# Optimization experiments

Hardware: AMD Instinct MI355X
Metric: run time of the kernel (lower is better)

Reference implementation:

```python
import jax, jax.numpy as jnp
from jax import lax

D_MODEL = 4096
BATCH = 4
SEQ = 2048
DEPTH = 2

PLE_DIM = 256
N_BRANCHES = 3
BRANCH_WIDTH = D_MODEL // 2
GMLP_CHUNK = 128
GMLP_GROUPS = 8
SWA_HEAD_DIM = 64
SWA_Q_HEADS = BRANCH_WIDTH // SWA_HEAD_DIM
SWA_KV_HEADS = 4
SWA_WINDOW = 128
SWA_BLOCK = 128
ROT_DIM = SWA_HEAD_DIM // 4
ROPE_THETA = 500000.0
MLSTM_HEADS = 4
MLSTM_V_DIM = BRANCH_WIDTH // MLSTM_HEADS
MLSTM_QK_DIM = MLSTM_V_DIM // 2
MLSTM_CHUNK = 64
GATE_SOFTCAP = 15.0
NORM_EPS = 1e-6
NEG_INF = -1e30

SPLIT_SIZES = (
    BRANCH_WIDTH, BRANCH_WIDTH, BRANCH_WIDTH,
    SWA_Q_HEADS * SWA_HEAD_DIM, SWA_KV_HEADS * SWA_HEAD_DIM,
    SWA_KV_HEADS * SWA_HEAD_DIM, BRANCH_WIDTH,
    MLSTM_HEADS * MLSTM_QK_DIM, MLSTM_HEADS * MLSTM_QK_DIM,
    MLSTM_HEADS * MLSTM_V_DIM, MLSTM_HEADS, MLSTM_HEADS,
    BRANCH_WIDTH, BRANCH_WIDTH,
    N_BRANCHES * D_MODEL,
)
N_IN = sum(SPLIT_SIZES)


def rms_norm(x, g):
    xf = x.astype(jnp.float32)
    y = xf * lax.rsqrt(jnp.mean(xf * xf, axis=-1, keepdims=True) + NORM_EPS)
    return (y * g.astype(jnp.float32)).astype(x.dtype)


def layer_norm(x, g, b):
    xf = x.astype(jnp.float32)
    mu = jnp.mean(xf, axis=-1, keepdims=True)
    var = jnp.mean(jnp.square(xf - mu), axis=-1, keepdims=True)
    y = (xf - mu) * lax.rsqrt(var + NORM_EPS)
    return (y * g.astype(jnp.float32) + b.astype(jnp.float32)).astype(x.dtype)


def softcap(z):
    return GATE_SOFTCAP * jnp.tanh(z / GATE_SOFTCAP)


def apply_partial_rope(t, cos, sin):
    half = ROT_DIM // 2
    t1 = t[..., :half].astype(jnp.float32)
    t2 = t[..., half:ROT_DIM].astype(jnp.float32)
    rot = jnp.concatenate([t1 * cos - t2 * sin, t2 * cos + t1 * sin], axis=-1).astype(t.dtype)
    return jnp.concatenate([rot, t[..., ROT_DIM:]], axis=-1)


def gmlp_branch(u, v, ln_g, ln_b, ws, bs):
    B, S, W = v.shape
    nc = S // GMLP_CHUNK
    u = jax.nn.gelu(u, approximate=False)
    v = layer_norm(jax.nn.gelu(v, approximate=False), ln_g, ln_b)
    vg = v.reshape(B, nc, GMLP_CHUNK, GMLP_GROUPS, W // GMLP_GROUPS)
    w_causal = jnp.tril(ws)
    mixed = jnp.einsum('gts,bnsgc->bntgc', w_causal, vg) + bs.T[None, None, :, :, None]
    return u * mixed.reshape(B, S, W)


def swa_branch(q, k, v, sinks, cos, sin):
    B, S, _ = q.shape
    G = SWA_Q_HEADS // SWA_KV_HEADS
    nb = S // SWA_BLOCK
    q = apply_partial_rope(q.reshape(B, S, SWA_Q_HEADS, SWA_HEAD_DIM), cos, sin)
    k = apply_partial_rope(k.reshape(B, S, SWA_KV_HEADS, SWA_HEAD_DIM), cos, sin)
    v = v.reshape(B, S, SWA_KV_HEADS, SWA_HEAD_DIM)
    qb = q.reshape(B, nb, SWA_BLOCK, SWA_KV_HEADS, G, SWA_HEAD_DIM)

    def band(t):
        tp = jnp.pad(t, ((0, 0), (SWA_BLOCK, 0), (0, 0), (0, 0)))
        tp = tp.reshape(B, nb + 1, SWA_BLOCK, SWA_KV_HEADS, SWA_HEAD_DIM)
        return jnp.concatenate([tp[:, :-1], tp[:, 1:]], axis=2)

    kb, vb = band(k), band(v)
    s = jnp.einsum('bnqhgd,bnkhd->bnhgqk', qb, kb).astype(jnp.float32) * (SWA_HEAD_DIM ** -0.5)
    qi = jnp.arange(SWA_BLOCK)[:, None]
    kj = jnp.arange(2 * SWA_BLOCK)[None, :]
    diff = qi + SWA_BLOCK - kj
    local = (diff >= 0) & (diff < SWA_WINDOW)
    not_pad = (jnp.arange(nb)[:, None, None] > 0) | (kj >= SWA_BLOCK)[None]
    mask = local[None] & not_pad
    s = jnp.where(mask[None, :, None, None], s, NEG_INF)
    sink = sinks.astype(jnp.float32).reshape(SWA_KV_HEADS, G)[None, None, :, :, None, None]
    sink = jnp.broadcast_to(sink, s.shape[:-1] + (1,))
    probs = jax.nn.softmax(jnp.concatenate([s, sink], axis=-1), axis=-1)[..., :-1]
    o = jnp.einsum('bnhgqk,bnkhd->bnqhgd', probs.astype(v.dtype), vb)
    return o.reshape(B, S, SWA_Q_HEADS * SWA_HEAD_DIM)


def mlstm_chunkwise(q, k, v, ig, lf):
    B, S, H, dk = q.shape
    dv = v.shape[-1]
    L = MLSTM_CHUNK
    nc = S // L

    def to_chunks(t):
        if t.ndim == 4:
            return t.reshape(B, nc, L, H, t.shape[-1]).transpose(1, 0, 3, 2, 4)
        return t.reshape(B, nc, L, H).transpose(1, 0, 3, 2)

    causal = jnp.tril(jnp.ones((L, L), dtype=bool))

    def step(carry, xs):
        C, n, m = carry
        qc, kc, vc, ic, fc = xs
        b = jnp.cumsum(fc, axis=-1)
        log_d = b[..., :, None] - b[..., None, :] + ic[..., None, :]
        log_d = jnp.where(causal, log_d, NEG_INF)
        m_inter = b + m[..., None]
        m_t = jnp.maximum(m_inter, jnp.max(log_d, axis=-1))
        s = jnp.einsum('bhqd,bhkd->bhqk', qc, kc) * jnp.exp(log_d - m_t[..., None])
        a = jnp.exp(m_inter - m_t)
        num = jnp.einsum('bhqk,bhkv->bhqv', s, vc) + a[..., None] * jnp.einsum('bhqd,bhdv->bhqv', qc, C)
        den = jnp.sum(s, axis=-1) + a * jnp.einsum('bhqd,bhd->bhq', qc, n)
        h = num / jnp.maximum(jnp.abs(den), jnp.exp(-m_t))[..., None]
        g = b[..., -1]
        w_log = g[..., None] - b + ic
        m_new = jnp.maximum(g + m, jnp.max(w_log, axis=-1))
        w = jnp.exp(w_log - m_new[..., None])
        decay = jnp.exp(g + m - m_new)
        C = decay[..., None, None] * C + jnp.einsum('bhl,bhld,bhlv->bhdv', w, kc, vc)
        n = decay[..., None] * n + jnp.einsum('bhl,bhld->bhd', w, kc)
        return (C, n, m_new), h

    init = (jnp.zeros((B, H, dk, dv), jnp.float32), jnp.zeros((B, H, dk), jnp.float32),
            jnp.zeros((B, H), jnp.float32))
    _, hs = lax.scan(step, init, (to_chunks(q), to_chunks(k), to_chunks(v), to_chunks(ig), to_chunks(lf)))
    return hs.transpose(1, 0, 3, 2, 4).reshape(B, S, H, dv)


def mlstm_branch(q, k, v, i_pre, f_pre, o_pre, ib, fb, norm_g):
    B, S, _ = q.shape
    qf = q.reshape(B, S, MLSTM_HEADS, MLSTM_QK_DIM).astype(jnp.float32) * (MLSTM_QK_DIM ** -0.5)
    kf = k.reshape(B, S, MLSTM_HEADS, MLSTM_QK_DIM).astype(jnp.float32)
    vf = v.reshape(B, S, MLSTM_HEADS, MLSTM_V_DIM).astype(jnp.float32)
    ig = softcap(i_pre.astype(jnp.float32) + ib.astype(jnp.float32))
    lf = jax.nn.log_sigmoid(softcap(f_pre.astype(jnp.float32) + fb.astype(jnp.float32)))
    h = mlstm_chunkwise(qf, kf, vf, ig, lf)
    h = h * lax.rsqrt(jnp.mean(h * h, axis=-1, keepdims=True) + NORM_EPS)
    h = h.reshape(B, S, MLSTM_HEADS * MLSTM_V_DIM) * norm_g.astype(jnp.float32)
    return h.astype(o_pre.dtype) * jax.nn.sigmoid(o_pre)


def split_columns(proj):
    idx, acc = [], 0
    for sz in SPLIT_SIZES[:-1]:
        acc += sz
        idx.append(acc)
    return jnp.split(proj, idx, axis=-1)


def hybrid_layer(x, p_l, cos, sin, norm_pre, w_in, gmlp_ln_g, gmlp_ln_b, gmlp_ws, gmlp_bs,
                 attn_sinks, mlstm_ib, mlstm_fb, mlstm_norm_g, w_branch, w_out, norm_post,
                 ple_proj, ple_norm, ple_gate):
    B, S, D = x.shape
    h = rms_norm(x, norm_pre)
    proj = jnp.einsum('bsd,dn->bsn', h, w_in)
    (a_u, a_v, a_z, b_q, b_k, b_v, b_z,
     c_q, c_k, c_v, c_i, c_f, c_o, c_z, gates) = split_columns(proj)
    y_a = gmlp_branch(a_u, a_v, gmlp_ln_g, gmlp_ln_b, gmlp_ws, gmlp_bs) * jax.nn.silu(a_z)
    y_b = swa_branch(b_q, b_k, b_v, attn_sinks, cos, sin) * jax.nn.silu(b_z)
    y_c = mlstm_branch(c_q, c_k, c_v, c_i, c_f, c_o, mlstm_ib, mlstm_fb, mlstm_norm_g) * jax.nn.silu(c_z)
    ys = jnp.stack([y_a, y_b, y_c], axis=2)
    br = jnp.einsum('bsjc,jcd->bsjd', ys, w_branch)
    g = jax.nn.sigmoid(gates.reshape(B, S, N_BRANCHES, D))
    mixed = jnp.sum(g * br, axis=2)
    x = x + rms_norm(jnp.einsum('bsd,de->bse', mixed, w_out), norm_post)
    e = rms_norm(jnp.einsum('bsp,pd->bsd', p_l, ple_proj), ple_norm)
    x = x + jax.nn.sigmoid(jnp.einsum('bsd,de->bse', x, ple_gate)) * e
    return x


def setup_inputs(seed: int = 0) -> dict:
    key = jax.random.key(seed)
    ks = jax.random.split(key, 20)

    def nrm(k, shape, scale):
        return jax.random.normal(k, shape, jnp.float32) * scale

    x = nrm(ks[0], (BATCH, SEQ, D_MODEL), 1.0)
    p = nrm(ks[1], (DEPTH, BATCH, SEQ, PLE_DIM), 1.0)
    start = jax.random.randint(ks[2], (BATCH, 1), 0, 4096, dtype=jnp.int32)
    positions = start + jnp.arange(SEQ, dtype=jnp.int32)[None, :]
    norm_pre = 1.0 + nrm(ks[3], (DEPTH, D_MODEL), 0.05)
    w_in = nrm(ks[4], (DEPTH, D_MODEL, N_IN), D_MODEL ** -0.5)
    gmlp_ln_g = 1.0 + nrm(ks[5], (DEPTH, BRANCH_WIDTH), 0.05)
    gmlp_ln_b = nrm(ks[6], (DEPTH, BRANCH_WIDTH), 0.02)
    gmlp_ws = nrm(ks[7], (DEPTH, GMLP_GROUPS, GMLP_CHUNK, GMLP_CHUNK), GMLP_CHUNK ** -0.5)
    gmlp_bs = 1.0 + nrm(ks[8], (DEPTH, GMLP_GROUPS, GMLP_CHUNK), 0.05)
    attn_sinks = nrm(ks[9], (DEPTH, SWA_Q_HEADS), 0.5)
    mlstm_ib = nrm(ks[10], (DEPTH, MLSTM_HEADS), 0.1)
    mlstm_fb = jnp.linspace(3.0, 6.0, MLSTM_HEADS, dtype=jnp.float32)[None, :] + nrm(ks[11], (DEPTH, MLSTM_HEADS), 0.1)
# ... rest of the reference not shown
```

## Files before the change

### kernel.hip

```cpp
#include <hip/hip_runtime.h>
#include <cstdio>
#include <cstdint>

#define LAS __attribute__((address_space(3)))
#define GAS __attribute__((address_space(1)))
typedef unsigned short bf16_t;
typedef short bf16x8 __attribute__((ext_vector_type(8)));
typedef float f32x4 __attribute__((ext_vector_type(4)));
typedef float f32x2 __attribute__((ext_vector_type(2)));
typedef unsigned u32x4 __attribute__((ext_vector_type(4)));
typedef unsigned u32x2 __attribute__((ext_vector_type(2)));

typedef GAS float gfloat; typedef GAS bf16_t gbf16; typedef GAS int gint; typedef GAS char gchar; typedef GAS unsigned char guchar; typedef GAS unsigned gunsigned;
typedef GAS f32x4 gf32x4; typedef GAS f32x2 gf32x2; typedef GAS u32x4 gu32x4; typedef GAS u32x2 gu32x2;
constexpr int M_ROWS = 8192, SEQ = 2048, DM = 4096, BW = 2048, NLAYER = 2;
constexpr int N_IN = 31240, IF_COL = 14848;
constexpr int NT_IN = 123;
constexpr int N_IN_T = NT_IN * 256;
constexpr float NORM_EPS = 1e-6f;

__device__ __forceinline__ unsigned cvt_pk_bf16(float lo, float hi) { unsigned r; asm("v_cvt_pk_bf16_f32 %0, %1, %2" : "=v"(r) : "v"(lo), "v"(hi)); return r; }
__device__ __forceinline__ float bf_lo(unsigned w) { return __uint_as_float(w << 16); }
__device__ __forceinline__ float bf_hi(unsigned w) { return __uint_as_float(w & 0xffff0000u); }
__device__ __forceinline__ float bf1(bf16_t b) { return __uint_as_float(((unsigned)b) << 16); }
// ... 636 lines not shown
        for (int dt = 0; dt < 4; ++dt) o[dt] = (f32x4){0.f, 0.f, 0.f, 0.f};
#pragma unroll
        for (int kk = 0; kk < 8; ++kk) { const bf16x8 pf = mk_frag(pack4(s[2 * kk]), pack4(s[2 * kk + 1]));
#pragma unroll
            for (int dt = 0; dt < 4; ++dt) { const LAS unsigned char* vp = F.lds + SW_VT + (16 * dt + r16) * SW_VS + (32 * kk + 4 * q4) * 2;
                const bf16x8 a = mk_frag(*(const LAS u32x2*)vp, *(const LAS u32x2*)(vp + 32)); o[dt] = MFMA16(a, pf, o[dt]); } }
        const size_t ro = (size_t)(r0 + qi) * BW + hq * 64 + 4 * q4;
#pragma unroll
        for (int dt = 0; dt < 4; ++dt) { const u32x2 zb = *(const gu32x2*)(BZ + ro + 16 * dt); f32x4 y;
            y[0] = o[dt][0] * inv * bf_lo(zb.x); y[1] = o[dt][1] * inv * bf_hi(zb.x); y[2] = o[dt][2] * inv * bf_lo(zb.y); y[3] = o[dt][3] * inv * bf_hi(zb.y);
            *(gu32x2*)(YB + ro + 16 * dt) = pack4(y); }
        __syncthreads();
    }
}

constexpr int ML_QL = 0, ML_KL = 33792, ML_KWT = 67584, ML_VT = 104448, ML_CT = 109056, ML_X = 126480, ML_GATE = 135696, ML_GSZ = 1344, ML_RS = 528, ML_TS = 144;
static_assert(ML_GATE + 2 * ML_GSZ <= ARGS_OFF, "mLSTM LDS map");
__device__ __forceinline__ float wave_scan_add(float v, int lane) {
#pragma unroll
    for (int d = 1; d < 64; d <<= 1) { const float t = __shfl_up(v, d); if (lane >= d) v += t; }
    return v;
}
__device__ __forceinline__ float wave_scan_max(float v, int lane) {
#pragma unroll
    for (int d = 1; d < 64; d <<= 1) { const float t = __shfl_up(v, d); if (lane >= d) v = fmaxf(v, t); }
    return v;
}
__device__ __forceinline__ float softcap15(float z) { const float e = __expf(z * (2.0f / 15.0f)); return 15.0f * (1.0f - 2.0f * __builtin_amdgcn_rcpf(e + 1.0f)); }
__device__ __forceinline__ void mlstm_unit(const Ctx& F, int b, int h, int sl, guchar* ws, const gfloat* ibp, const gfloat* fbp) {
    int tid = F.tid; LAUNDER_V(tid); const int lane = tid & 63, w = F.wave, r16 = lane & 15, q4 = lane >> 4;
    const gbf16* CQ = (const gbf16*)(ws + WS_CQ) + h * 256; const gbf16* CK = (const gbf16*)(ws + WS_CK) + h * 256; const gbf16* CV = (const gbf16*)(ws + WS_CV) + h * 512 + sl * 32;
    const gfloat* IFB = (const gfloat*)(ws + WS_IF);
    gbf16* NUM = (gbf16*)(ws + WS_NUM) + h * 512 + sl * 32; gfloat* SSQC = (gfloat*)(ws + WS_SSQC); gfloat* DNB = (gfloat*)(ws + WS_DN);
    const int rowb = b * SEQ;
    const bf16x8 ones = frag_const(0x3f803f80u), zeros = frag_const(0u);
    for (int i = tid; i < 33 * ML_RS / 16; i += NTHREADS) *(LAS u32x4*)(F.lds + ML_CT + i * 16) = (u32x4){0u, 0u, 0u, 0u};
    f32x4 st[2][3];
#pragma unroll
    for (int i = 0; i < 2; ++i)
#pragma unroll
        for (int dt = 0; dt < 3; ++dt) st[i][dt] = (f32x4){0.f, 0.f, 0.f, 0.f};
    float m_prev = 0.f;
    const float ibv = ibp[h], fbv = fbp[h];
    u32x4 qreg[4], kreg[4], vreg; float gi = 0.f, gf = 0.f;
#define ML_LOAD(c) do { const int rc_ = rowb + (c) * 64; _Pragma("unroll") for (int k_ = 0; k_ < 4; ++k_) { const int it_ = tid + 512 * k_, s_ = it_ >> 5, ch_ = it_ & 31; \
        qreg[k_] = *(const gu32x4*)(CQ + (size_t)(rc_ + s_) * 1024 + 8 * ch_); kreg[k_] = *(const gu32x4*)(CK + (size_t)(rc_ + s_) * 1024 + 8 * ch_); } \
        if (tid < 256) vreg = *(const gu32x4*)(CV + (size_t)(rc_ + (tid >> 2)) * BW + 8 * (tid & 3)); } while (0)
#define ML_GLOAD(c) do { if (w == 7) { const int r_ = rowb + (c) * 64 + lane; gi = IFB[(size_t)r_ * 8 + h]; gf = IFB[(size_t)r_ * 8 + 4 + h]; } } while (0)
#define ML_GPREP(par) do { if (w == 7) { const float ig_ = softcap15(gi + ibv); const float z_ = softcap15(gf + fbv); \
        const float lf_ = -(fmaxf(-z_, 0.f) + log1pf(__expf(-fabsf(z_)))); const float bc_ = wave_scan_add(lf_, lane); const float u_ = ig_ - bc_; const float pm_ = wave_scan_max(u_, lane); \
        const float Mv_ = fmaxf(m_prev, pm_); const float M63_ = __shfl(Mv_, 63); const float g_ = __shfl(bc_, 63); \
        LAS float* gp_ = (LAS float*)(F.lds + ML_GATE + (par) * ML_GSZ); gp_[lane] = u_; gp_[64 + lane] = Mv_; gp_[128 + lane] = __expf(m_prev - Mv_); gp_[192 + lane] = __expf(-(bc_ + Mv_)); \
        gp_[256 + lane] = __expf(u_ - M63_); if (lane == 0) gp_[320] = __expf(m_prev - M63_); m_prev = g_ + M63_; } } while (0)
#define ML_WRITE() do { _Pragma("unroll") for (int k_ = 0; k_ < 4; ++k_) { const int it_ = tid + 512 * k_, s_ = it_ >> 5, ch_ = it_ & 31; \
        *(LAS u32x4*)(F.lds + ML_QL + s_ * ML_RS + ch_ * 16) = qreg[k_]; *(LAS u32x4*)(F.lds + ML_KL + s_ * ML_RS + ch_ * 16) = kreg[k_]; } \
        if (tid < 256) { const int s_ = tid >> 2, ch_ = tid & 3; const unsigned e_[4] = {vreg.x, vreg.y, vreg.z, vreg.w}; \
            _Pragma("unroll") for (int i_ = 0; i_ < 8; ++i_) *(LAS bf16_t*)(F.lds + ML_VT + (8 * ch_ + i_) * ML_TS + 2 * s_) = (bf16_t)((e_[i_ >> 1] >> ((i_ & 1) * 16)) & 0xffffu); } } while (0)
    ML_LOAD(0); ML_GLOAD(0);
    ML_GPREP(0);
    ML_GLOAD(1);
    ML_WRITE();
    __syncthreads();
    for (int c = 0; c < 32; ++c) {
        const int par = c & 1; const LAS float* gp = (const LAS float*)(F.lds + ML_GATE + par * ML_GSZ);
        const int rowc = rowb + c * 64;
        if (c + 1 < 32) { ML_LOAD(c + 1); ML_GPREP(par ^ 1); if (c + 2 < 32) ML_GLOAD(c + 2); }
#pragma unroll
        for (int k = 0; k < 4; ++k) { const int item = tid + 512 * k, dk = item & 255, so = item >> 8;
            const f32x4 w0 = *(const LAS f32x4*)(gp + 256 + 8 * so), w1 = *(const LAS f32x4*)(gp + 256 + 8 * so + 4); const float wv[8] = {w0[0], w0[1], w0[2], w0[3], w1[0], w1[1], w1[2], w1[3]};
            float kv[8];
#pragma unroll
            for (int j = 0; j < 8; ++j) kv[j] = bf1(*(const LAS bf16_t*)(F.lds + ML_KL + (8 * so + j) * ML_RS + 2 * dk)) * wv[j];
            *(LAS u32x4*)(F.lds + ML_KWT + dk * ML_TS + so * 16) = (u32x4){cvt_pk_bf16(kv[0], kv[1]), cvt_pk_bf16(kv[2], kv[3]), cvt_pk_bf16(kv[4], kv[5]), cvt_pk_bf16(kv[6], kv[7])}; }
        f32x4 oacc[3];
#pragma unroll
        for (int dt = 0; dt < 3; ++dt) oacc[dt] = (f32x4){0.f, 0.f, 0.f, 0.f};
        if (w < 4) {
            const int T = w;
            bf16x8 bq[8];
#pragma unroll
            for (int ks = 0; ks < 8; ++ks) bq[ks] = *(const LAS bf16x8*)(F.lds + ML_QL + (16 * T + r16) * ML_RS + ks * 64 + q4 * 16);
            f32x4 sa[4];
#pragma unroll
            for (int s4 = 0; s4 < 4; ++s4) { sa[s4] = (f32x4){0.f, 0.f, 0.f, 0.f};
                if (s4 <= T) {
#pragma unroll
                    for (int ks = 0; ks < 8; ++ks) { const bf16x8 a = *(const LAS bf16x8*)(F.lds + ML_KL + (16 * s4 + r16) * ML_RS + ks * 64 + q4 * 16); sa[s4] = MFMA16(a, bq[ks], sa[s4]); } } }
            const int tl = 16 * T + r16; const float Mt = gp[64 + tl];
#pragma unroll
            for (int s4 = 0; s4 < 4; ++s4) { const f32x4 uu = *(const LAS f32x4*)(gp + 16 * s4 + 4 * q4);
#pragma unroll
                for (int e = 0; e < 4; ++e) { const int sl_ = 16 * s4 + 4 * q4 + e; sa[s4][e] = (sl_ <= tl) ? sa[s4][e] * __expf(uu[e] - Mt) : 0.f; } }
#pragma unroll
            for (int kk = 0; kk < 2; ++kk) { const bf16x8 pf = mk_frag(pack4(sa[2 * kk]), pack4(sa[2 * kk + 1]));
#pragma unroll
                for (int dt = 0; dt < 3; ++dt) { bf16x8 a;
                    if (dt < 2) { const LAS unsigned char* vp = F.lds + ML_VT + (16 * dt + r16) * ML_TS + (32 * kk + 4 * q4) * 2; a = mk_frag(*(const LAS u32x2*)vp, *(const LAS u32x2*)(vp + 32)); }
                    else a = (r16 == 0) ? ones : zeros;
                    oacc[dt] = MFMA16(a, pf, oacc[dt]); } }
        } else {
            const int T = w - 4; f32x4 ia[3];
#pragma unroll
            for (int dt = 0; dt < 3; ++dt) ia[dt] = (f32x4){0.f, 0.f, 0.f, 0.f};
#pragma unroll
            for (int ks = 0; ks < 8; ++ks) { const bf16x8 bqv = *(const LAS bf16x8*)(F.lds + ML_QL + (16 * T + r16) * ML_RS + ks * 64 + q4 * 16);
#pragma unroll
                for (int dt = 0; dt < 3; ++dt) { bf16x8 a;
                    if (dt < 2) a = *(const LAS bf16x8*)(F.lds + ML_CT + (16 * dt + r16) * ML_RS + ks * 64 + q4 * 16);
                    else { a = *(const LAS bf16x8*)(F.lds + ML_CT + 32 * ML_RS + ks * 64 + q4 * 16); if (r16 != 0) a = zeros; }
                    ia[dt] = MFMA16(a, bqv, ia[dt]); } }
            const int tl = 16 * T + r16;
            *(LAS f32x4*)(F.lds + ML_X + tl * 144 + (4 * q4) * 4) = ia[0]; *(LAS f32x4*)(F.lds + ML_X + tl * 144 + (16 + 4 * q4) * 4) = ia[1];
            if (q4 == 0) *(LAS f32x4*)(F.lds + ML_X + tl * 144 + 32 * 4) = ia[2];
        }
        __syncthreads();
        if (w < 4) {
            const int tl = 16 * w + r16; const float at = gp[128 + tl], en = gp[192 + tl];
            const f32x4 x0 = *(const LAS f32x4*)(F.lds + ML_X + tl * 144 + (4 * q4) * 4), x1 = *(const LAS f32x4*)(F.lds + ML_X + tl * 144 + (16 + 4 * q4) * 4);
            const float xd = *(const LAS float*)(F.lds + ML_X + tl * 144 + 32 * 4);
            const f32x4 n0 = oacc[0] + x0 * at, n1 = oacc[1] + x1 * at;
            float den = oacc[2][0] + xd * at; den = __shfl(den, r16);
            float sq = (n0[0] * n0[0] + n0[1] * n0[1]) + (n0[2] * n0[2] + n0[3] * n0[3]) + (n1[0] * n1[0] + n1[1] * n1[1]) + (n1[2] * n1[2] + n1[3] * n1[3]);
            sq += __shfl_xor(sq, 16); sq += __shfl_xor(sq, 32);
            const size_t ro = (size_t)(rowc + tl) * BW + 4 * q4;
            *(gu32x2*)(NUM + ro) = pack4(n0); *(gu32x2*)(NUM + ro + 16) = pack4(n1);
            if (q4 == 0) { SSQC[(size_t)(rowc + tl) * 64 + h * 16 + sl] = sq; if (sl == 0) DNB[(size_t)(rowc + tl) * 4 + h] = fmaxf(fabsf(den), en); }
        }
        { const float dec = gp[320];
#pragma unroll
          for (int i = 0; i < 2; ++i)
#pragma unroll
              for (int dt = 0; dt < 3; ++dt) st[i][dt] = st[i][dt] * dec;
#pragma unroll
          for (int kk = 0; kk < 2; ++kk) { bf16x8 a[2], bv[3];
#pragma unroll
              for (int i = 0; i < 2; ++i) a[i] = *(const LAS bf16x8*)(F.lds + ML_KWT + (32 * w + 16 * i + r16) * ML_TS + kk * 64 + q4 * 16);
#pragma unroll
              for (int dt = 0; dt < 2; ++dt) bv[dt] = *(const LAS bf16x8*)(F.lds + ML_VT + (16 * dt + r16) * ML_TS + kk * 64 + q4 * 16);
              bv[2] = (r16 == 0) ? ones : zeros;
#pragma unroll
              for (int i = 0; i < 2; ++i)
#pragma unroll
                  for (int dt = 0; dt < 3; ++dt) st[i][dt] = MFMA16(a[i], bv[dt], st[i][dt]); }
#pragma unroll
          for (int i = 0; i < 2; ++i) {
#pragma unroll
              for (int dt = 0; dt < 2; ++dt) *(LAS u32x2*)(F.lds + ML_CT + (16 * dt + r16) * ML_RS + (32 * w + 16 * i + 4 * q4) * 2) = pack4(st[i][dt]);
              if (r16 == 0) *(LAS u32x2*)(F.lds + ML_CT + 32 * ML_RS + (32 * w + 16 * i + 4 * q4) * 2) = pack4(st[i][2]); } }
        __syncthreads();
        if (c + 1 < 32) ML_WRITE();
        __syncthreads();
    }
#undef ML_LOAD
#undef ML_GLOAD
#undef ML_GPREP
#undef ML_WRITE
}

__device__ __forceinline__ void p2b_finalize(const Ctx& F, guchar* ws, const gfloat* norm_g) {
    int lane = F.lane; LAUNDER_V(lane); const int gw = F.vcu * NWAVES + F.wave, NGW = F.G * NWAVES;
    const gbf16* NUM = (const gbf16*)(ws + WS_NUM); const gbf16* CO = (const gbf16*)(ws + WS_CO); const gbf16* CZ = (const gbf16*)(ws + WS_CZ);
    gbf16* YC = (gbf16*)(ws + WS_YA) + (size_t)2 * M_ROWS * BW;
    for (int m = gw; m < M_ROWS; m += NGW) {
        float s = ((const gfloat*)(ws + WS_SSQC))[(size_t)m * 64 + lane];
        s += __shfl_xor(s, 1); s += __shfl_xor(s, 2); s += __shfl_xor(s, 4); s += __shfl_xor(s, 8);
        const float dn = ((const gfloat*)(ws + WS_DN))[(size_t)m * 4 + (lane >> 4)];
        const float inv = 1.0f / dn; const float sc = inv * rsqrtf(s * (1.0f / 512.0f) * inv * inv + NORM_EPS);
#pragma unroll
        for (int it = 0; it < 4; ++it) { const float f = __shfl(sc, 16 * it); const size_t o = (size_t)m * BW + (size_t)(it * 64 + lane) * 8;
            const u32x4 nb = *(const gu32x4*)(NUM + o), ob = *(const gu32x4*)(CO + o), zb = *(const gu32x4*)(CZ + o);
            const f32x4 g0 = *(const gf32x4*)(norm_g + (it * 64 + lane) * 8), g1 = *(const gf32x4*)(norm_g + (it * 64 + lane) * 8 + 4);
            u32x4 y;
            y.x = cvt_pk_bf16(bf_lo(nb.x) * f * g0[0] * bf_lo(ob.x) * bf_lo(zb.x), bf_hi(nb.x) * f * g0[1] * bf_hi(ob.x) * bf_hi(zb.x));
            y.y = cvt_pk_bf16(bf_lo(nb.y) * f * g0[2] * bf_lo(ob.y) * bf_lo(zb.y), bf_hi(nb.y) * f * g0[3] * bf_hi(ob.y) * bf_hi(zb.y));
            y.z = cvt_pk_bf16(bf_lo(nb.z) * f * g1[0] * bf_lo(ob.z) * bf_lo(zb.z), bf_hi(nb.z) * f * g1[1] * bf_hi(ob.z) * bf_hi(zb.z));
            y.w = cvt_pk_bf16(bf_lo(nb.w) * f * g1[2] * bf_lo(ob.w) * bf_lo(zb.w), bf_hi(nb.w) * f * g1[3] * bf_hi(ob.w) * bf_hi(zb.w));
            *(gu32x4*)(YC + o) = y; }
    }
}
__device__ __forceinline__ void p4b_x1(const Ctx& F, guchar* ws, const gfloat* xin, const gfloat* npost) {
    int lane = F.lane; LAUNDER_V(lane); const int gw = F.vcu * NWAVES + F.wave, NGW = F.G * NWAVES;
    const gbf16* OUT = (const gbf16*)(ws + WS_OUT); gbf16* X1B = (gbf16*)(ws + WS_X1B);
    for (int m = gw; m < M_ROWS; m += NGW) {
        const float so = wave_sum(((const gfloat*)(ws + WS_OUTP))[(size_t)m * 64 + lane]), se = wave_sum(((const gfloat*)(ws + WS_ERP))[(size_t)m * 64 + lane]);
        const float rso = rsqrtf(so * (1.0f / DM) + NORM_EPS), rse = rsqrtf(se * (1.0f / DM) + NORM_EPS);
        if (lane == 0) { ((gfloat*)(ws + WS_RSO))[m] = rso; ((gfloat*)(ws + WS_RSE))[m] = rse; }
#pragma unroll
        for (int it = 0; it < 8; ++it) { const int c = (it * 64 + lane) * 8; const size_t o = (size_t)m * DM + c;
            const f32x4 x0 = *(const gf32x4*)(xin + o), x1 = *(const gf32x4*)(xin + o + 4), n0 = *(const gf32x4*)(npost + c), n1 = *(const gf32x4*)(npost + c + 4);
            const u32x4 ob = *(const gu32x4*)(OUT + o); u32x4 y;
            y.x = cvt_pk_bf16(x0[0] + bf_lo(ob.x) * rso * n0[0], x0[1] + bf_hi(ob.x) * rso * n0[1]);
            y.y = cvt_pk_bf16(x0[2] + bf_lo(ob.y) * rso * n0[2], x0[3] + bf_hi(ob.y) * rso * n0[3]);
            y.z = cvt_pk_bf16(x1[0] + bf_lo(ob.z) * rso * n1[0], x1[1] + bf_hi(ob.z) * rso * n1[1]);
            y.w = cvt_pk_bf16(x1[2] + bf_lo(ob.w) * rso * n1[2], x1[3] + bf_hi(ob.w) * rso * n1[3]);
            *(gu32x4*)(X1B + o) = y; }
    }
}

#ifndef REP_P0
#define REP_P0 1
#endif
#ifndef REP_P1
#define REP_P1 1
#endif
#ifndef REP_ML
#define REP_ML 1
#endif
#ifndef REP_SW
#define REP_SW 1
// ... 55 lines not shown
        { const Ctx Fp = FL(); guchar* ws = WSL(); pg8::SchedPlain S; S.T.init(M_ROWS / 256, NT_IN, Fp.G, Fp.bx); S.A = (const gchar*)(ws + WS_XB); S.B = (const gchar*)(ws + WS_WIN + (size_t)l * SZ_WIN);
          S.astep = (size_t)256 * DM * 2; S.bstep = (size_t)256 * DM * 2;
          pg8::EpiSq E{(gbf16*)(ws + WS_END), (gfloat*)(ws + WS_END + (size_t)M_ROWS * 31488 * 2)};
          pg8::gemm_phase<pg8::EpiSq, pg8::SchedPlain>(FL().lds, DM, DM, DM, S, E); }
#endif
        { const Ctx Fq = FL(); const int nwg_ = (M_ROWS / 256) * NT_IN, rem_ = nwg_ % Fq.G;
          if (rem_ == 0 || Fq.bx >= rem_) { const int me = rem_ ? Fq.bx - rem_ : Fq.bx, nw = rem_ ? Fq.G - rem_ : Fq.G;
            { const Ctx Fp = FL(); guchar* ws = WSL(); pg8::SchedPlain S; S.T.init(M_ROWS / 256, DM / 256, nw, me); S.A = (const gchar*)(ws + WS_PB + (size_t)l * M_ROWS * 256 * 2); S.B = (const gchar*)(ws + WS_WPP + (size_t)l * SZ_WPP);
              S.astep = (size_t)256 * 256 * 2; S.bstep = (size_t)256 * 256 * 2;
              pg8::EpiSq E{(gbf16*)(ws + WS_ERAW), (gfloat*)(ws + WS_ERP)};
              pg8::gemm_phase<pg8::EpiSq, pg8::SchedPlain>(FL().lds, 256, 256, 256, S, E); }
            if (l == 0) tr_run(FL(), TR_DEFER0, TR_DEFER1, 0x7fffffff, 0x7fffffff, me, nw, ARGP(const gfloat*, 4), ARGP(const gfloat*, 3), ARGP(const gfloat*, 13), ARGP(const gfloat*, 14), ARGP(const gfloat*, 18), ARGP(const gfloat*, 16), WSL()); } }
#endif
        for (int rb_ = 0; rb_ < REP_BAR; ++rb_) xcd_barrier(bar);
#ifndef SKIP_ML
        for (int rep_ = 0; rep_ < REP_ML; ++rep_) { const Ctx Fp = FL(); guchar* ws = WSL(); for (int u = Fp.vcu; u < 256; u += Fp.G) mlstm_unit(Fp, u >> 6, (u >> 4) & 3, u & 15, ws, ARGP(const gfloat*, 10) + l * 4, ARGP(const gfloat*, 11) + l * 4); }
#endif
#ifndef SKIP_SW
        for (int rep_ = 0; rep_ < REP_SW; ++rep_) { const Ctx Fp = FL(); guchar* ws = WSL(); for (int u = Fp.vcu; u < 256; u += Fp.G) swa_unit(Fp, u >> 6, (u >> 2) & 15, u & 3, ws, ARGP(const gfloat*, 9) + l * 32); }
#endif
#ifndef SKIP_GM
        for (int rep_ = 0; rep_ < REP_GM; ++rep_) { const Ctx Fp = FL(); guchar* ws = WSL(); for (int u = Fp.vcu; u < 512; u += Fp.G) gmlp_unit(Fp, u >> 7, (u >> 3) & 15, u & 7, ws, ARGP(const gfloat*, 5) + l * BW, ARGP(const gfloat*, 6) + l * BW, ARGP(const gfloat*, 7) + (size_t)l * 8 * 128 * 128, ARGP(const gfloat*, 8) + l * 8 * 128); }
#endif
        for (int rb_ = 0; rb_ < REP_BAR; ++rb_) xcd_barrier(bar);
#ifndef SKIP_P2B
        for (int rep_ = 0; rep_ < REP_THIN; ++rep_) p2b_finalize(FL(), WSL(), ARGP(const gfloat*, 12) + l * BW);
#endif
        for (int rb_ = 0; rb_ < REP_BAR; ++rb_) xcd_barrier(bar);
#ifndef PROBE_NOSTORE
#define PROBE_NOSTORE 0
#endif
#ifdef PROBE_K1024
        for (int rep_ = 0; rep_ < 4; ++rep_) { const Ctx Fp = FL(); guchar* ws = WSL(); pg8::SchedPlain S; S.T.init(M_ROWS / 256, DM / 256, Fp.G, Fp.bx); S.A = (const gchar*)(ws + WS_YA); S.B = (const gchar*)(ws + WS_WOUT + (size_t)l * SZ_WSQ);
          S.astep = (size_t)256 * DM * 2; S.bstep = (size_t)256 * DM * 2;
          pg8::EpiSq E{PROBE_NOSTORE ? (gbf16*)nullptr : (gbf16*)(ws + WS_END), (gfloat*)(ws + WS_END + (size_t)M_ROWS * 31488 * 2)};
          pg8::gemm_phase<pg8::EpiSq, pg8::SchedPlain>(FL().lds, 1024, DM, DM, S, E); }
#endif
#ifdef PROBE_P3CHEAP
        { const Ctx Fp = FL(); guchar* ws = WSL(); pg8::SchedBranch S; S.T.init(M_ROWS / 256, DM / 256, Fp.G, Fp.bx); S.A = (const gchar*)(ws + WS_YA); S.B = (const gchar*)(ws + WS_WBR + (size_t)l * SZ_WBR);
          S.astep = (size_t)256 * BW * 2; S.bstep = (size_t)256 * BW * 2; S.aseg = SZ_ROWS_BW; S.bseg = (size_t)DM * BW * 2;
          pg8::EpiSq E{(gbf16*)(ws + WS_END), (gfloat*)(ws + WS_END + (size_t)M_ROWS * 31488 * 2)};
// ... 2 lines not shown
#ifndef SKIP_P3
        for (int rep_ = 0; rep_ < REP_P3; ++rep_) { const Ctx Fp = FL(); guchar* ws = WSL(); pg8::SchedBranch S; S.T.init(M_ROWS / 256, DM / 256, Fp.G, Fp.bx); S.A = (const gchar*)(ws + WS_YA); S.B = (const gchar*)(ws + WS_WBR + (size_t)l * SZ_WBR);
          S.astep = (size_t)256 * BW * 2; S.bstep = (size_t)256 * BW * 2; S.aseg = SZ_ROWS_BW; S.bseg = (size_t)DM * BW * 2;
          pg8::EpiBranch E{(const gbf16*)(ws + WS_G), (gbf16*)(ws + WS_MIX)};
          pg8::gemm_phase<pg8::EpiBranch, pg8::SchedBranch>(FL().lds, BW, BW, BW, S, E); }
#endif
        for (int rb_ = 0; rb_ < REP_BAR; ++rb_) xcd_barrier(bar);
#ifndef SKIP_P4
        for (int rep_ = 0; rep_ < REP_P4; ++rep_) { const Ctx Fp = FL(); guchar* ws = WSL(); pg8::SchedPlain S; S.T.init(M_ROWS / 256, DM / 256, Fp.G, Fp.bx); S.A = (const gchar*)(ws + WS_MIX); S.B = (const gchar*)(ws + WS_WOUT + (size_t)l * SZ_WSQ);
          S.astep = (size_t)256 * DM * 2; S.bstep = (size_t)256 * DM * 2;
          pg8::EpiSq E{(gbf16*)(ws + WS_OUT), (gfloat*)(ws + WS_OUTP)};
          pg8::gemm_phase<pg8::EpiSq, pg8::SchedPlain>(FL().lds, DM, DM, DM, S, E); }
#endif
        for (int rb_ = 0; rb_ < REP_BAR; ++rb_) xcd_barrier(bar);
#ifndef SKIP_P4B
        for (int rep_ = 0; rep_ < REP_THIN; ++rep_) p4b_x1(FL(), WSL(), xin, ARGP(const gfloat*, 15) + l * DM);
#endif
        for (int rb_ = 0; rb_ < REP_BAR; ++rb_) xcd_barrier(bar);
#ifndef SKIP_P5
        { const Ctx Fp = FL(); guchar* ws = WSL(); pg8::SchedPlain S; S.T.init(M_ROWS / 256, DM / 256, Fp.G, Fp.bx); S.A = (const gchar*)(ws + WS_X1B); S.B = (const gchar*)(ws + WS_WPG + (size_t)l * SZ_WSQ);
          S.astep = (size_t)256 * DM * 2; S.bstep = (size_t)256 * DM * 2;
          pg8::EpiPle E{xin, ARGP(gfloat*, 19), (gbf16*)(ws + WS_XB), (const gbf16*)(ws + WS_OUT), (const gbf16*)(ws + WS_ERAW), (const gfloat*)(ws + WS_RSO), (const gfloat*)(ws + WS_RSE),
                        ARGP(const gfloat*, 15) + l * DM, ARGP(const gfloat*, 17) + l * DM, (gfloat*)(ws + WS_CTL + CTL_SSQ1), l == NLAYER - 1 ? 1 : 0};
          pg8::gemm_phase<pg8::EpiPle, pg8::SchedPlain>(FL().lds, DM, DM, DM, S, E); }
#endif
        if (l + 1 < NLAYER) for (int rb_ = 0; rb_ < REP_BAR; ++rb_) xcd_barrier(bar);
    }
}

extern "C" void kernel_launch(void* const* d_in, const int* in_sizes, int n_in, void* d_out, int out_size, void* d_ws, size_t ws_size, hipStream_t stream) {
    static int grid = 0;
// ... 19 lines not shown
```

Before: 6.380 ms.

## Restructure mLSTM chunk loop: double-buffer K, transposed LDS reads, fuse output gating

The mLSTM unit now double-buffers K and a gate-weighted V image in LDS, so the next chunk's write overlaps the current state update and one barrier per chunk is dropped. The separate K-weighting transpose pass is replaced by ds_read_tr16 transposed fragment reads, with the chunk-end weights folded into V instead. Output-gate, SiLU-gate and norm-gain multiplies move from p2b_finalize into the mLSTM epilogue, so finalize only applies the row scale. Wave scans now use DPP and readlane instead of shuffles, and p4b reads the bf16 residual instead of f32 x. These save global traffic and LDS passes but use more LDS, change rounding order, and the bf16 residual lowers precision.

```diff
diff --git a/kernel.hip b/kernel.hip
--- a/kernel.hip
+++ b/kernel.hip
@@ -674,22 +674,49 @@
     }
 }
 
-constexpr int ML_QL = 0, ML_KL = 33792, ML_KWT = 67584, ML_VT = 104448, ML_CT = 109056, ML_X = 126480, ML_GATE = 135696, ML_GSZ = 1344, ML_RS = 528, ML_TS = 144;
+#ifndef ML_R1A
+#define ML_R1A 1
+#endif
+#ifndef ML_R1B
+#define ML_R1B 1
+#endif
+#ifndef ML_RWR
+#define ML_RWR 1
+#endif
+constexpr int ML_QL = 0, ML_KA = 33792, ML_KB = 67584, ML_VT = 101376, ML_VW = 105984, ML_VW2 = 110736, ML_CT = 115488, ML_X = 132912, ML_GATE = 142128, ML_GSZ = 1344, ML_RS = 528, ML_TS = 144;
 static_assert(ML_GATE + 2 * ML_GSZ <= ARGS_OFF, "mLSTM LDS map");
+typedef short s16x4 __attribute__((ext_vector_type(4)));
+__device__ __forceinline__ bf16x8 tr_frag8(const LAS unsigned char* img, int rs, int row0, int col0, int r16) {
+    const LAS unsigned char* p0 = img + (row0 + (r16 >> 2)) * rs + (col0 + 4 * (r16 & 3)) * 2;
+    const s16x4 a = __builtin_amdgcn_ds_read_tr16_b64_v4i16((LAS s16x4*)p0);
+    const s16x4 b = __builtin_amdgcn_ds_read_tr16_b64_v4i16((LAS s16x4*)(p0 + 4 * rs));
+    return __builtin_shufflevector(a, b, 0, 1, 2, 3, 4, 5, 6, 7);
+}
+__device__ __forceinline__ float dpp_shr(float v, float ident, int n) {
+    const int r = n == 1 ? __builtin_amdgcn_update_dpp(__float_as_int(ident), __float_as_int(v), 0x111, 0xf, 0xf, false)
+                : n == 2 ? __builtin_amdgcn_update_dpp(__float_as_int(ident), __float_as_int(v), 0x112, 0xf, 0xf, false)
+                : n == 4 ? __builtin_amdgcn_update_dpp(__float_as_int(ident), __float_as_int(v), 0x114, 0xf, 0xf, false)
+                         : __builtin_amdgcn_update_dpp(__float_as_int(ident), __float_as_int(v), 0x118, 0xf, 0xf, false);
+    return __int_as_float(r);
+}
 __device__ __forceinline__ float wave_scan_add(float v, int lane) {
-#pragma unroll
-    for (int d = 1; d < 64; d <<= 1) { const float t = __shfl_up(v, d); if (lane >= d) v += t; }
-    return v;
+    v += dpp_shr(v, 0.f, 1); v += dpp_shr(v, 0.f, 2); v += dpp_shr(v, 0.f, 4); v += dpp_shr(v, 0.f, 8);
+    const float t0 = __int_as_float(__builtin_amdgcn_readlane(__float_as_int(v), 15)), t1 = __int_as_float(__builtin_amdgcn_readlane(__float_as_int(v), 31)), t2 = __int_as_float(__builtin_amdgcn_readlane(__float_as_int(v), 47));
+    const int row = lane >> 4; const float add = row == 0 ? 0.f : (row == 1 ? t0 : (row == 2 ? t0 + t1 : (t0 + t1) + t2));
+    return v + add;
 }
 __device__ __forceinline__ float wave_scan_max(float v, int lane) {
-#pragma unroll
-    for (int d = 1; d < 64; d <<= 1) { const float t = __shfl_up(v, d); if (lane >= d) v = fmaxf(v, t); }
-    return v;
+    const float NI = -3.0e38f;
+    v = fmaxf(v, dpp_shr(v, NI, 1)); v = fmaxf(v, dpp_shr(v, NI, 2)); v = fmaxf(v, dpp_shr(v, NI, 4)); v = fmaxf(v, dpp_shr(v, NI, 8));
+    const float t0 = __int_as_float(__builtin_amdgcn_readlane(__float_as_int(v), 15)), t1 = __int_as_float(__builtin_amdgcn_readlane(__float_as_int(v), 31)), t2 = __int_as_float(__builtin_amdgcn_readlane(__float_as_int(v), 47));
+    const int row = lane >> 4; const float mx = row == 0 ? NI : (row == 1 ? t0 : (row == 2 ? fmaxf(t0, t1) : fmaxf(fmaxf(t0, t1), t2)));
+    return fmaxf(v, mx);
 }
 __device__ __forceinline__ float softcap15(float z) { const float e = __expf(z * (2.0f / 15.0f)); return 15.0f * (1.0f - 2.0f * __builtin_amdgcn_rcpf(e + 1.0f)); }
-__device__ __forceinline__ void mlstm_unit(const Ctx& F, int b, int h, int sl, guchar* ws, const gfloat* ibp, const gfloat* fbp) {
+__device__ __forceinline__ void mlstm_unit(const Ctx& F, int b, int h, int sl, guchar* ws, const gfloat* ibp, const gfloat* fbp, const gfloat* norm_g) {
     int tid = F.tid; LAUNDER_V(tid); const int lane = tid & 63, w = F.wave, r16 = lane & 15, q4 = lane >> 4;
     const gbf16* CQ = (const gbf16*)(ws + WS_CQ) + h * 256; const gbf16* CK = (const gbf16*)(ws + WS_CK) + h * 256; const gbf16* CV = (const gbf16*)(ws + WS_CV) + h * 512 + sl * 32;
+    const gbf16* CO = (const gbf16*)(ws + WS_CO) + h * 512 + sl * 32; const gbf16* CZ = (const gbf16*)(ws + WS_CZ) + h * 512 + sl * 32;
     const gfloat* IFB = (const gfloat*)(ws + WS_IF);
     gbf16* NUM = (gbf16*)(ws + WS_NUM) + h * 512 + sl * 32; gfloat* SSQC = (gfloat*)(ws + WS_SSQC); gfloat* DNB = (gfloat*)(ws + WS_DN);
     const int rowb = b * SEQ;
@@ -702,6 +729,7 @@
         for (int dt = 0; dt < 3; ++dt) st[i][dt] = (f32x4){0.f, 0.f, 0.f, 0.f};
     float m_prev = 0.f;
     const float ibv = ibp[h], fbv = fbp[h];
+    const f32x4 ng0 = *(const gf32x4*)(norm_g + h * 512 + sl * 32 + 4 * q4), ng1 = *(const gf32x4*)(norm_g + h * 512 + sl * 32 + 16 + 4 * q4);
     u32x4 qreg[4], kreg[4], vreg; float gi = 0.f, gf = 0.f;
 #define ML_LOAD(c) do { const int rc_ = rowb + (c) * 64; _Pragma("unroll") for (int k_ = 0; k_ < 4; ++k_) { const int it_ = tid + 512 * k_, s_ = it_ >> 5, ch_ = it_ & 31; \
         qreg[k_] = *(const gu32x4*)(CQ + (size_t)(rc_ + s_) * 1024 + 8 * ch_); kreg[k_] = *(const gu32x4*)(CK + (size_t)(rc_ + s_) * 1024 + 8 * ch_); } \
@@ -709,30 +737,33 @@
 #define ML_GLOAD(c) do { if (w == 7) { const int r_ = rowb + (c) * 64 + lane; gi = IFB[(size_t)r_ * 8 + h]; gf = IFB[(size_t)r_ * 8 + 4 + h]; } } while (0)
 #define ML_GPREP(par) do { if (w == 7) { const float ig_ = softcap15(gi + ibv); const float z_ = softcap15(gf + fbv); \
         const float lf_ = -(fmaxf(-z_, 0.f) + log1pf(__expf(-fabsf(z_)))); const float bc_ = wave_scan_add(lf_, lane); const float u_ = ig_ - bc_; const float pm_ = wave_scan_max(u_, lane); \
-        const float Mv_ = fmaxf(m_prev, pm_); const float M63_ = __shfl(Mv_, 63); const float g_ = __shfl(bc_, 63); \
+        const float Mv_ = fmaxf(m_prev, pm_); const float M63_ = __int_as_float(__builtin_amdgcn_readlane(__float_as_int(Mv_), 63)); const float g_ = __int_as_float(__builtin_amdgcn_readlane(__float_as_int(bc_), 63)); \
         LAS float* gp_ = (LAS float*)(F.lds + ML_GATE + (par) * ML_GSZ); gp_[lane] = u_; gp_[64 + lane] = Mv_; gp_[128 + lane] = __expf(m_prev - Mv_); gp_[192 + lane] = __expf(-(bc_ + Mv_)); \
         gp_[256 + lane] = __expf(u_ - M63_); if (lane == 0) gp_[320] = __expf(m_prev - M63_); m_prev = g_ + M63_; } } while (0)
-#define ML_WRITE() do { _Pragma("unroll") for (int k_ = 0; k_ < 4; ++k_) { const int it_ = tid + 512 * k_, s_ = it_ >> 5, ch_ = it_ & 31; \
-        *(LAS u32x4*)(F.lds + ML_QL + s_ * ML_RS + ch_ * 16) = qreg[k_]; *(LAS u32x4*)(F.lds + ML_KL + s_ * ML_RS + ch_ * 16) = kreg[k_]; } \
-        if (tid < 256) { const int s_ = tid >> 2, ch_ = tid & 3; const unsigned e_[4] = {vreg.x, vreg.y, vreg.z, vreg.w}; \
-            _Pragma("unroll") for (int i_ = 0; i_ < 8; ++i_) *(LAS bf16_t*)(F.lds + ML_VT + (8 * ch_ + i_) * ML_TS + 2 * s_) = (bf16_t)((e_[i_ >> 1] >> ((i_ & 1) * 16)) & 0xffffu); } } while (0)
+#define ML_WRITE(kb_, vw_, gpn_) do { _Pragma("unroll") for (int k_ = 0; k_ < 4; ++k_) { const int it_ = tid + 512 * k_, s_ = it_ >> 5, ch_ = it_ & 31; \
+        *(LAS u32x4*)(F.lds + ML_QL + s_ * ML_RS + ch_ * 16) = qreg[k_]; *(LAS u32x4*)(F.lds + (kb_) + s_ * ML_RS + ch_ * 16) = kreg[k_]; } \
+        if (tid < 256) { const int s_ = tid >> 2, ch_ = tid & 3; const unsigned e_[4] = {vreg.x, vreg.y, vreg.z, vreg.w}; const float ws_ = (gpn_)[256 + s_]; \
+            _Pragma("unroll") for (int i_ = 0; i_ < 8; ++i_) { const unsigned hv_ = (e_[i_ >> 1] >> ((i_ & 1) * 16)) & 0xffffu; \
+                *(LAS bf16_t*)(F.lds + ML_VT + (8 * ch_ + i_) * ML_TS + 2 * s_) = (bf16_t)hv_; \
+                *(LAS bf16_t*)(F.lds + (vw_) + (8 * ch_ + i_) * ML_TS + 2 * s_) = (bf16_t)(cvt_pk_bf16(__uint_as_float(hv_ << 16) * ws_, 0.f) & 0xffffu); } \
+            if (ch_ == 0) *(LAS bf16_t*)(F.lds + (vw_) + 32 * ML_TS + 2 * s_) = (bf16_t)(cvt_pk_bf16(ws_, 0.f) & 0xffffu); } } while (0)
     ML_LOAD(0); ML_GLOAD(0);
     ML_GPREP(0);
     ML_GLOAD(1);
-    ML_WRITE();
+    __syncthreads();
+    ML_WRITE(ML_KA, ML_VW, ((const LAS float*)(F.lds + ML_GATE)));
     __syncthreads();
     for (int c = 0; c < 32; ++c) {
         const int par = c & 1; const LAS float* gp = (const LAS float*)(F.lds + ML_GATE + par * ML_GSZ);
+        const int vt = ML_VT, kb = par ? ML_KB : ML_KA, kbn = par ? ML_KA : ML_KB, vw = par ? ML_VW2 : ML_VW, vwn = par ? ML_VW : ML_VW2;
+        const LAS float* gpn = (const LAS float*)(F.lds + ML_GATE + (par ^ 1) * ML_GSZ);
         const int rowc = rowb + c * 64;
         if (c + 1 < 32) { ML_LOAD(c + 1); ML_GPREP(par ^ 1); if (c + 2 < 32) ML_GLOAD(c + 2); }
-#pragma unroll
-        for (int k = 0; k < 4; ++k) { const int item = tid + 512 * k, dk = item & 255, so = item >> 8;
-            const f32x4 w0 = *(const LAS f32x4*)(gp + 256 + 8 * so), w1 = *(const LAS f32x4*)(gp + 256 + 8 * so + 4); const float wv[8] = {w0[0], w0[1], w0[2], w0[3], w1[0], w1[1], w1[2], w1[3]};
-            float kv[8];
-#pragma unroll
-            for (int j = 0; j < 8; ++j) kv[j] = bf1(*(const LAS bf16_t*)(F.lds + ML_KL + (8 * so + j) * ML_RS + 2 * dk)) * wv[j];
-            *(LAS u32x4*)(F.lds + ML_KWT + dk * ML_TS + so * 16) = (u32x4){cvt_pk_bf16(kv[0], kv[1]), cvt_pk_bf16(kv[2], kv[3]), cvt_pk_bf16(kv[4], kv[5]), cvt_pk_bf16(kv[6], kv[7])}; }
+        u32x2 ob0 = {0u, 0u}, ob1 = {0u, 0u}, zb0 = {0u, 0u}, zb1 = {0u, 0u};
+        if (w < 4) { const size_t ro = (size_t)(rowc + 16 * w + r16) * BW + 4 * q4;
+            ob0 = *(const gu32x2*)(CO + ro); ob1 = *(const gu32x2*)(CO + ro + 16); zb0 = *(const gu32x2*)(CZ + ro); zb1 = *(const gu32x2*)(CZ + ro + 16); }
         f32x4 oacc[3];
+        for (int rp_ = 0; rp_ < ML_R1B; ++rp_) {
 #pragma unroll
         for (int dt = 0; dt < 3; ++dt) oacc[dt] = (f32x4){0.f, 0.f, 0.f, 0.f};
         if (w < 4) {
@@ -745,7 +776,7 @@
             for (int s4 = 0; s4 < 4; ++s4) { sa[s4] = (f32x4){0.f, 0.f, 0.f, 0.f};
                 if (s4 <= T) {
 #pragma unroll
-                    for (int ks = 0; ks < 8; ++ks) { const bf16x8 a = *(const LAS bf16x8*)(F.lds + ML_KL + (16 * s4 + r16) * ML_RS + ks * 64 + q4 * 16); sa[s4] = MFMA16(a, bq[ks], sa[s4]); } } }
+                    for (int ks = 0; ks < 8; ++ks) { const bf16x8 a = *(const LAS bf16x8*)(F.lds + kb + (16 * s4 + r16) * ML_RS + ks * 64 + q4 * 16); sa[s4] = MFMA16(a, bq[ks], sa[s4]); } } }
             const int tl = 16 * T + r16; const float Mt = gp[64 + tl];
 #pragma unroll
             for (int s4 = 0; s4 < 4; ++s4) { const f32x4 uu = *(const LAS f32x4*)(gp + 16 * s4 + 4 * q4);
@@ -755,7 +786,7 @@
             for (int kk = 0; kk < 2; ++kk) { const bf16x8 pf = mk_frag(pack4(sa[2 * kk]), pack4(sa[2 * kk + 1]));
 #pragma unroll
                 for (int dt = 0; dt < 3; ++dt) { bf16x8 a;
-                    if (dt < 2) { const LAS unsigned char* vp = F.lds + ML_VT + (16 * dt + r16) * ML_TS + (32 * kk + 4 * q4) * 2; a = mk_frag(*(const LAS u32x2*)vp, *(const LAS u32x2*)(vp + 32)); }
+                    if (dt < 2) { const LAS unsigned char* vp = F.lds + vt + (16 * dt + r16) * ML_TS + (32 * kk + 4 * q4) * 2; a = mk_frag(*(const LAS u32x2*)vp, *(const LAS u32x2*)(vp + 32)); }
                     else a = (r16 == 0) ? ones : zeros;
                     oacc[dt] = MFMA16(a, pf, oacc[dt]); } }
         } else {
@@ -772,6 +803,7 @@
             const int tl = 16 * T + r16;
             *(LAS f32x4*)(F.lds + ML_X + tl * 144 + (4 * q4) * 4) = ia[0]; *(LAS f32x4*)(F.lds + ML_X + tl * 144 + (16 + 4 * q4) * 4) = ia[1];
             if (q4 == 0) *(LAS f32x4*)(F.lds + ML_X + tl * 144 + 32 * 4) = ia[2];
+        }
         }
         __syncthreads();
         if (w < 4) {
@@ -783,7 +815,10 @@
             float sq = (n0[0] * n0[0] + n0[1] * n0[1]) + (n0[2] * n0[2] + n0[3] * n0[3]) + (n1[0] * n1[0] + n1[1] * n1[1]) + (n1[2] * n1[2] + n1[3] * n1[3]);
             sq += __shfl_xor(sq, 16); sq += __shfl_xor(sq, 32);
             const size_t ro = (size_t)(rowc + tl) * BW + 4 * q4;
-            *(gu32x2*)(NUM + ro) = pack4(n0); *(gu32x2*)(NUM + ro + 16) = pack4(n1);
+            f32x4 t0, t1;
+            t0[0] = n0[0] * ng0[0] * bf_lo(ob0.x) * bf_lo(zb0.x); t0[1] = n0[1] * ng0[1] * bf_hi(ob0.x) * bf_hi(zb0.x); t0[2] = n0[2] * ng0[2] * bf_lo(ob0.y) * bf_lo(zb0.y); t0[3] = n0[3] * ng0[3] * bf_hi(ob0.y) * bf_hi(zb0.y);
+            t1[0] = n1[0] * ng1[0] * bf_lo(ob1.x) * bf_lo(zb1.x); t1[1] = n1[1] * ng1[1] * bf_hi(ob1.x) * bf_hi(zb1.x); t1[2] = n1[2] * ng1[2] * bf_lo(ob1.y) * bf_lo(zb1.y); t1[3] = n1[3] * ng1[3] * bf_hi(ob1.y) * bf_hi(zb1.y);
+            *(gu32x2*)(NUM + ro) = pack4(t0); *(gu32x2*)(NUM + ro + 16) = pack4(t1);
             if (q4 == 0) { SSQC[(size_t)(rowc + tl) * 64 + h * 16 + sl] = sq; if (sl == 0) DNB[(size_t)(rowc + tl) * 4 + h] = fmaxf(fabsf(den), en); }
         }
         { const float dec = gp[320];
@@ -794,10 +829,10 @@
 #pragma unroll
           for (int kk = 0; kk < 2; ++kk) { bf16x8 a[2], bv[3];
 #pragma unroll
-              for (int i = 0; i < 2; ++i) a[i] = *(const LAS bf16x8*)(F.lds + ML_KWT + (32 * w + 16 * i + r16) * ML_TS + kk * 64 + q4 * 16);
-#pragma unroll
-              for (int dt = 0; dt < 2; ++dt) bv[dt] = *(const LAS bf16x8*)(F.lds + ML_VT + (16 * dt + r16) * ML_TS + kk * 64 + q4 * 16);
-              bv[2] = (r16 == 0) ? ones : zeros;
+              for (int i = 0; i < 2; ++i) a[i] = tr_frag8(F.lds + kb, ML_RS, 32 * kk + 8 * q4, 32 * w + 16 * i, r16);
+#pragma unroll
+              for (int dt = 0; dt < 2; ++dt) bv[dt] = *(const LAS bf16x8*)(F.lds + vw + (16 * dt + r16) * ML_TS + kk * 64 + q4 * 16);
+              bv[2] = *(const LAS bf16x8*)(F.lds + vw + 32 * ML_TS + kk * 64 + q4 * 16); if (r16 != 0) bv[2] = zeros;
 #pragma unroll
               for (int i = 0; i < 2; ++i)
 #pragma unroll
@@ -807,8 +842,7 @@
 #pragma unroll
               for (int dt = 0; dt < 2; ++dt) *(LAS u32x2*)(F.lds + ML_CT + (16 * dt + r16) * ML_RS + (32 * w + 16 * i + 4 * q4) * 2) = pack4(st[i][dt]);
               if (r16 == 0) *(LAS u32x2*)(F.lds + ML_CT + 32 * ML_RS + (32 * w + 16 * i + 4 * q4) * 2) = pack4(st[i][2]); } }
-        __syncthreads();
-        if (c + 1 < 32) ML_WRITE();
+        for (int rp_ = 0; rp_ < ML_RWR; ++rp_) if (c + 1 < 32) ML_WRITE(kbn, vwn, gpn);
         __syncthreads();
     }
 #undef ML_LOAD
@@ -817,10 +851,9 @@
 #undef ML_WRITE
 }
 
-__device__ __forceinline__ void p2b_finalize(const Ctx& F, guchar* ws, const gfloat* norm_g) {
+__device__ __forceinline__ void p2b_finalize(const Ctx& F, guchar* ws) {
     int lane = F.lane; LAUNDER_V(lane); const int gw = F.vcu * NWAVES + F.wave, NGW = F.G * NWAVES;
-    const gbf16* NUM = (const gbf16*)(ws + WS_NUM); const gbf16* CO = (const gbf16*)(ws + WS_CO); const gbf16* CZ = (const gbf16*)(ws + WS_CZ);
-    gbf16* YC = (gbf16*)(ws + WS_YA) + (size_t)2 * M_ROWS * BW;
+    const gbf16* NUM = (const gbf16*)(ws + WS_NUM); gbf16* YC = (gbf16*)(ws + WS_YA) + (size_t)2 * M_ROWS * BW;
     for (int m = gw; m < M_ROWS; m += NGW) {
         float s = ((const gfloat*)(ws + WS_SSQC))[(size_t)m * 64 + lane];
         s += __shfl_xor(s, 1); s += __shfl_xor(s, 2); s += __shfl_xor(s, 4); s += __shfl_xor(s, 8);
@@ -828,31 +861,26 @@
         const float inv = 1.0f / dn; const float sc = inv * rsqrtf(s * (1.0f / 512.0f) * inv * inv + NORM_EPS);
 #pragma unroll
         for (int it = 0; it < 4; ++it) { const float f = __shfl(sc, 16 * it); const size_t o = (size_t)m * BW + (size_t)(it * 64 + lane) * 8;
-            const u32x4 nb = *(const gu32x4*)(NUM + o), ob = *(const gu32x4*)(CO + o), zb = *(const gu32x4*)(CZ + o);
-            const f32x4 g0 = *(const gf32x4*)(norm_g + (it * 64 + lane) * 8), g1 = *(const gf32x4*)(norm_g + (it * 64 + lane) * 8 + 4);
-            u32x4 y;
-            y.x = cvt_pk_bf16(bf_lo(nb.x) * f * g0[0] * bf_lo(ob.x) * bf_lo(zb.x), bf_hi(nb.x) * f * g0[1] * bf_hi(ob.x) * bf_hi(zb.x));
-            y.y = cvt_pk_bf16(bf_lo(nb.y) * f * g0[2] * bf_lo(ob.y) * bf_lo(zb.y), bf_hi(nb.y) * f * g0[3] * bf_hi(ob.y) * bf_hi(zb.y));
-            y.z = cvt_pk_bf16(bf_lo(nb.z) * f * g1[0] * bf_lo(ob.z) * bf_lo(zb.z), bf_hi(nb.z) * f * g1[1] * bf_hi(ob.z) * bf_hi(zb.z));
-            y.w = cvt_pk_bf16(bf_lo(nb.w) * f * g1[2] * bf_lo(ob.w) * bf_lo(zb.w), bf_hi(nb.w) * f * g1[3] * bf_hi(ob.w) * bf_hi(zb.w));
+            const u32x4 nb = *(const gu32x4*)(NUM + o); u32x4 y;
+            y.x = cvt_pk_bf16(bf_lo(nb.x) * f, bf_hi(nb.x) * f); y.y = cvt_pk_bf16(bf_lo(nb.y) * f, bf_hi(nb.y) * f);
+            y.z = cvt_pk_bf16(bf_lo(nb.z) * f, bf_hi(nb.z) * f); y.w = cvt_pk_bf16(bf_lo(nb.w) * f, bf_hi(nb.w) * f);
             *(gu32x4*)(YC + o) = y; }
     }
 }
-__device__ __forceinline__ void p4b_x1(const Ctx& F, guchar* ws, const gfloat* xin, const gfloat* npost) {
+__device__ __forceinline__ void p4b_x1(const Ctx& F, guchar* ws, const gfloat* npost) {
     int lane = F.lane; LAUNDER_V(lane); const int gw = F.vcu * NWAVES + F.wave, NGW = F.G * NWAVES;
-    const gbf16* OUT = (const gbf16*)(ws + WS_OUT); gbf16* X1B = (gbf16*)(ws + WS_X1B);
+    const gbf16* OUT = (const gbf16*)(ws + WS_OUT); const gbf16* XB = (const gbf16*)(ws + WS_XB); gbf16* X1B = (gbf16*)(ws + WS_X1B);
     for (int m = gw; m < M_ROWS; m += NGW) {
         const float so = wave_sum(((const gfloat*)(ws + WS_OUTP))[(size_t)m * 64 + lane]), se = wave_sum(((const gfloat*)(ws + WS_ERP))[(size_t)m * 64 + lane]);
         const float rso = rsqrtf(so * (1.0f / DM) + NORM_EPS), rse = rsqrtf(se * (1.0f / DM) + NORM_EPS);
         if (lane == 0) { ((gfloat*)(ws + WS_RSO))[m] = rso; ((gfloat*)(ws + WS_RSE))[m] = rse; }
 #pragma unroll
         for (int it = 0; it < 8; ++it) { const int c = (it * 64 + lane) * 8; const size_t o = (size_t)m * DM + c;
-            const f32x4 x0 = *(const gf32x4*)(xin + o), x1 = *(const gf32x4*)(xin + o + 4), n0 = *(const gf32x4*)(npost + c), n1 = *(const gf32x4*)(npost + c + 4);
-            const u32x4 ob = *(const gu32x4*)(OUT + o); u32x4 y;
-            y.x = cvt_pk_bf16(x0[0] + bf_lo(ob.x) * rso * n0[0], x0[1] + bf_hi(ob.x) * rso * n0[1]);
-            y.y = cvt_pk_bf16(x0[2] + bf_lo(ob.y) * rso * n0[2], x0[3] + bf_hi(ob.y) * rso * n0[3]);
-            y.z = cvt_pk_bf16(x1[0] + bf_lo(ob.z) * rso * n1[0], x1[1] + bf_hi(ob.z) * rso * n1[1]);
-            y.w = cvt_pk_bf16(x1[2] + bf_lo(ob.w) * rso * n1[2], x1[3] + bf_hi(ob.w) * rso * n1[3]);
+            const u32x4 xb = *(const gu32x4*)(XB + o), ob = *(const gu32x4*)(OUT + o); const f32x4 n0 = *(const gf32x4*)(npost + c), n1 = *(const gf32x4*)(npost + c + 4); u32x4 y;
+            y.x = cvt_pk_bf16(bf_lo(xb.x) + bf_lo(ob.x) * rso * n0[0], bf_hi(xb.x) + bf_hi(ob.x) * rso * n0[1]);
+            y.y = cvt_pk_bf16(bf_lo(xb.y) + bf_lo(ob.y) * rso * n0[2], bf_hi(xb.y) + bf_hi(ob.y) * rso * n0[3]);
+            y.z = cvt_pk_bf16(bf_lo(xb.z) + bf_lo(ob.z) * rso * n1[0], bf_hi(xb.z) + bf_hi(ob.z) * rso * n1[1]);
+            y.w = cvt_pk_bf16(bf_lo(xb.w) + bf_lo(ob.w) * rso * n1[2], bf_hi(xb.w) + bf_hi(ob.w) * rso * n1[3]);
             *(gu32x4*)(X1B + o) = y; }
     }
 }
@@ -938,7 +966,7 @@
 #endif
         for (int rb_ = 0; rb_ < REP_BAR; ++rb_) xcd_barrier(bar);
 #ifndef SKIP_ML
-        for (int rep_ = 0; rep_ < REP_ML; ++rep_) { const Ctx Fp = FL(); guchar* ws = WSL(); for (int u = Fp.vcu; u < 256; u += Fp.G) mlstm_unit(Fp, u >> 6, (u >> 4) & 3, u & 15, ws, ARGP(const gfloat*, 10) + l * 4, ARGP(const gfloat*, 11) + l * 4); }
+        for (int rep_ = 0; rep_ < REP_ML; ++rep_) { const Ctx Fp = FL(); guchar* ws = WSL(); for (int u = Fp.vcu; u < 256; u += Fp.G) mlstm_unit(Fp, u >> 6, (u >> 4) & 3, u & 15, ws, ARGP(const gfloat*, 10) + l * 4, ARGP(const gfloat*, 11) + l * 4, ARGP(const gfloat*, 12) + l * BW); }
 #endif
 #ifndef SKIP_SW
         for (int rep_ = 0; rep_ < REP_SW; ++rep_) { const Ctx Fp = FL(); guchar* ws = WSL(); for (int u = Fp.vcu; u < 256; u += Fp.G) swa_unit(Fp, u >> 6, (u >> 2) & 15, u & 3, ws, ARGP(const gfloat*, 9) + l * 32); }
@@ -948,7 +976,7 @@
 #endif
         for (int rb_ = 0; rb_ < REP_BAR; ++rb_) xcd_barrier(bar);
 #ifndef SKIP_P2B
-        for (int rep_ = 0; rep_ < REP_THIN; ++rep_) p2b_finalize(FL(), WSL(), ARGP(const gfloat*, 12) + l * BW);
+        for (int rep_ = 0; rep_ < REP_THIN; ++rep_) p2b_finalize(FL(), WSL());
 #endif
         for (int rb_ = 0; rb_ < REP_BAR; ++rb_) xcd_barrier(bar);
 #ifndef PROBE_NOSTORE
@@ -981,7 +1009,7 @@
 #endif
         for (int rb_ = 0; rb_ < REP_BAR; ++rb_) xcd_barrier(bar);
 #ifndef SKIP_P4B
-        for (int rep_ = 0; rep_ < REP_THIN; ++rep_) p4b_x1(FL(), WSL(), xin, ARGP(const gfloat*, 15) + l * DM);
+        for (int rep_ = 0; rep_ < REP_THIN; ++rep_) p4b_x1(FL(), WSL(), ARGP(const gfloat*, 15) + l * DM);
 #endif
         for (int rb_ = 0; rb_ < REP_BAR; ++rb_) xcd_barrier(bar);
 #ifndef SKIP_P5
```

Result: no change. 6.330 ms (-0.8%).
